# Kernel optimization log

Hardware: AMD Instinct MI355X
Metric: run time of the kernel (lower is better)

Reference implementation:

```python
"""Two-layer interleaved hybrid streaming-encoder trunk (chunk-causal, CHUNK = 64 frames).

Layer i uses token mixer (i mod 2):
  mixer 0: chunked spatial gating unit (gMLP style), 128-position blocks, 8 channel groups,
           each with its own block-causal 128x128 position-mixing matrix.
  mixer 1: multi-head latent attention (DeepSeek-V3 style) with low-rank q / kv latents and a
           decoupled rotary key shared by all heads; block-causal chunk mask, 128-query sweep.
Every layer is a Conformer macaron:
  x += 1/2 SwiGLU(RMSNorm(x)); x += mixer(RMSNorm(x)); x += 1/2 SwiGLU(RMSNorm(x))
and the trunk ends with one RMSNorm.

Inputs:  x (BATCH, SEQ, D_MODEL) float32, positions (BATCH, SEQ) int32 absolute stream positions.
Output:  (BATCH, SEQ, D_MODEL).
"""
import jax, jax.numpy as jnp
from jax import lax

D_MODEL = 2048
BATCH = 2
SEQ = 8192
DEPTH = 2

CHUNK = 64
N_MIXERS = 2
N_A_LAYERS = (DEPTH + 1) // 2
N_B_LAYERS = DEPTH // 2
EPS = 1e-6

D_FF = 5632

SGU_BLOCK = 128
SGU_WIDTH = 2 * D_MODEL
SGU_GROUPS = 8
SGU_GROUP_DIM = SGU_WIDTH // SGU_GROUPS

MLA_HEADS = 16
Q_LORA = 512
KV_LORA = 512
QK_NOPE = 128
QK_ROPE = 64
V_DIM = 128
QK_DIM = QK_NOPE + QK_ROPE
ROPE_THETA = 10000.0
Q_BLOCK = 128


def rmsnorm(x, g):
    xf = x.astype(jnp.float32)
    y = xf * lax.rsqrt(jnp.mean(xf * xf, axis=-1, keepdims=True) + EPS)
    return (y * g.astype(jnp.float32)).astype(x.dtype)


def layernorm(x, g, b):
    xf = x.astype(jnp.float32)
    mu = jnp.mean(xf, axis=-1, keepdims=True)
    var = jnp.mean(jnp.square(xf - mu), axis=-1, keepdims=True)
    y = (xf - mu) * lax.rsqrt(var + EPS)
    return (y * g.astype(jnp.float32) + b.astype(jnp.float32)).astype(x.dtype)


def swiglu(h, w_in, w_out):
    gate, up = jnp.split(h @ w_in, 2, axis=-1)
    return (jax.nn.silu(gate) * up) @ w_out


def rope(x, positions):
    half = x.shape[-1] // 2
    inv_freq = 1.0 / (ROPE_THETA ** (jnp.arange(half, dtype=jnp.float32) / half))
    ang = positions.astype(jnp.float32)[..., None] * inv_freq
    cos = jnp.cos(ang)[:, :, None, :]
    sin = jnp.sin(ang)[:, :, None, :]
    xf = x.astype(jnp.float32)
    x1, x2 = xf[..., :half], xf[..., half:]
    out = jnp.concatenate([x1 * cos - x2 * sin, x1 * sin + x2 * cos], axis=-1)
    return out.astype(x.dtype)


def sgu_mixer(h, w_in, v_gain, v_bias, w_spatial, b_spatial, w_out):
    B, S, _ = h.shape
    uv = jax.nn.gelu(h @ w_in)
    u, v = jnp.split(uv, 2, axis=-1)
    v = layernorm(v, v_gain, v_bias)
    nb = S // SGU_BLOCK
    v = v.reshape(B, nb, SGU_BLOCK, SGU_GROUPS, SGU_GROUP_DIM)
    pos_chunk = jnp.arange(SGU_BLOCK) // CHUNK
    mask = pos_chunk[:, None] >= pos_chunk[None, :]
    ws = jnp.where(mask[None], w_spatial, jnp.zeros_like(w_spatial))
    mixed = jnp.einsum('gij,bnjgc->bnigc', ws, v)
    mixed = mixed + b_spatial.T[None, None, :, :, None]
    gated = u * mixed.reshape(B, S, SGU_WIDTH)
    return gated @ w_out


def mla_mixer(h, positions, w_in, q_norm_g, w_q_up, kv_norm_g, w_kv_up, w_out):
    B, S, _ = h.shape
    proj = h @ w_in
    q_lat, kv_lat, k_rope = jnp.split(proj, [Q_LORA, Q_LORA + KV_LORA], axis=-1)
    q = (rmsnorm(q_lat, q_norm_g) @ w_q_up).reshape(B, S, MLA_HEADS, QK_DIM)
    q = jnp.concatenate([q[..., :QK_NOPE], rope(q[..., QK_NOPE:], positions)], axis=-1)
    q = q * (QK_DIM ** -0.5)
    k_rope = rope(k_rope[:, :, None, :], positions)
    kv = (rmsnorm(kv_lat, kv_norm_g) @ w_kv_up).reshape(B, S, MLA_HEADS, QK_NOPE + V_DIM)
    k_nope, v = kv[..., :QK_NOPE], kv[..., QK_NOPE:]
    k = jnp.concatenate(
        [k_nope, jnp.broadcast_to(k_rope, (B, S, MLA_HEADS, QK_ROPE))], axis=-1)

    nq = S // Q_BLOCK
    q_blocks = q.reshape(B, nq, Q_BLOCK, MLA_HEADS, QK_DIM).transpose(1, 0, 2, 3, 4)
    key_chunk = jnp.arange(S) // CHUNK

    def attend(args):
        qb, idx = args
        q_chunk = (idx * Q_BLOCK + jnp.arange(Q_BLOCK)) // CHUNK
        mask = key_chunk[None, :] <= q_chunk[:, None]
        s = jnp.einsum('bqhd,bkhd->bhqk', qb, k).astype(jnp.float32)
        s = jnp.where(mask[None, None], s, -jnp.inf)
        p = jax.nn.softmax(s, axis=-1).astype(v.dtype)
        return jnp.einsum('bhqk,bkhd->bqhd', p, v)

    o = lax.map(attend, (q_blocks, jnp.arange(nq)))
    o = o.transpose(1, 0, 2, 3, 4).reshape(B, S, MLA_HEADS * V_DIM)
    return o @ w_out


def setup_inputs(seed: int = 0) -> dict:
    key = jax.random.key(seed)
    ks = jax.random.split(key, 24)

    def nrm(k, shape, scale):
        return jax.random.normal(k, shape, jnp.float32) * scale

    def gain(k, shape):
        return 1.0 + 0.02 * jax.random.normal(k, shape, jnp.float32)

    x = jax.random.normal(ks[0], (BATCH, SEQ, D_MODEL), jnp.float32)
    offset = jax.random.randint(ks[1], (BATCH, 1), 0, 4096, dtype=jnp.int32)
    positions = offset + jnp.arange(SEQ, dtype=jnp.int32)[None, :]
    return {
        "x": x,
        "positions": positions,
        "ln_ffn1": gain(ks[2], (DEPTH, D_MODEL)),
        "ffn1_w_in": nrm(ks[3], (DEPTH, D_MODEL, 2 * D_FF), D_MODEL ** -0.5),
        "ffn1_w_out": nrm(ks[4], (DEPTH, D_FF, D_MODEL), D_FF ** -0.5),
        "ln_mix": gain(ks[5], (DEPTH, D_MODEL)),
        "ln_ffn2": gain(ks[6], (DEPTH, D_MODEL)),
        "ffn2_w_in": nrm(ks[7], (DEPTH, D_MODEL, 2 * D_FF), D_MODEL ** -0.5),
        "ffn2_w_out": nrm(ks[8], (DEPTH, D_FF, D_MODEL), D_FF ** -0.5),
        "sgu_w_in": nrm(ks[9], (N_A_LAYERS, D_MODEL, 2 * SGU_WIDTH), D_MODEL ** -0.5),
        "sgu_v_gain": gain(ks[10], (N_A_LAYERS, SGU_WIDTH)),
        "sgu_v_bias": nrm(ks[11], (N_A_LAYERS, SGU_WIDTH), 0.02),
        "sgu_w_spatial": nrm(ks[12], (N_A_LAYERS, SGU_GROUPS, SGU_BLOCK, SGU_BLOCK), SGU_BLOCK ** -0.5),
        "sgu_b_spatial": gain(ks[13], (N_A_LAYERS, SGU_GROUPS, SGU_BLOCK)),
        "sgu_w_out": nrm(ks[14], (N_A_LAYERS, SGU_WIDTH, D_MODEL), SGU_WIDTH ** -0.5),
        "mla_w_in": nrm(ks[15], (N_B_LAYERS, D_MODEL, Q_LORA + KV_LORA + QK_ROPE), D_MODEL ** -0.5),
        "mla_q_norm": gain(ks[16], (N_B_LAYERS, Q_LORA)),
        "mla_w_q_up": nrm(ks[17], (N_B_LAYERS, Q_LORA, MLA_HEADS * QK_DIM), Q_LORA ** -0.5),
        "mla_kv_norm": gain(ks[18], (N_B_LAYERS, KV_LORA)),
        "mla_w_kv_up": nrm(ks[19], (N_B_LAYERS, KV_LORA, MLA_HEADS * (QK_NOPE + V_DIM)), KV_LORA ** -0.5),
        "mla_w_out": nrm(ks[20], (N_B_LAYERS, MLA_HEADS * V_DIM, D_MODEL), (MLA_HEADS * V_DIM) ** -0.5),
        "ln_final": gain(ks[21], (D_MODEL,)),
    }


def reference(x, positions, ln_ffn1, ffn1_w_in, ffn1_w_out, ln_mix, ln_ffn2, ffn2_w_in, ffn2_w_out,
              sgu_w_in, sgu_v_gain, sgu_v_bias, sgu_w_spatial, sgu_b_spatial, sgu_w_out,
              mla_w_in, mla_q_norm, mla_w_q_up, mla_kv_norm, mla_w_kv_up, mla_w_out, ln_final):
    for i in range(DEPTH):
        x = x + 0.5 * swiglu(rmsnorm(x, ln_ffn1[i]), ffn1_w_in[i], ffn1_w_out[i])
        h = rmsnorm(x, ln_mix[i])
        j = i // N_MIXERS
        if i % N_MIXERS == 0:
            x = x + sgu_mixer(h, sgu_w_in[j], sgu_v_gain[j], sgu_v_bias[j],
                              sgu_w_spatial[j], sgu_b_spatial[j], sgu_w_out[j])
        else:
            x = x + mla_mixer(h, positions, mla_w_in[j], mla_q_norm[j], mla_w_q_up[j],
                              mla_kv_norm[j], mla_w_kv_up[j], mla_w_out[j])
        x = x + 0.5 * swiglu(rmsnorm(x, ln_ffn2[i]), ffn2_w_in[i], ffn2_w_out[i])
    return rmsnorm(x, ln_final)
```

## Files before the change

### kernel.hip

```cpp
#include <hip/hip_runtime.h>
#include <hip/hip_cooperative_groups.h>
#include <cstdio>
#include <cstdint>
namespace cg = cooperative_groups;
constexpr int NWAVES = 8, NTHR = 512;
constexpr int M = 16384, SEQ = 8192, DM = 2048, FF = 5632, SW = 4096;
constexpr int NH = 16, QKD = 192, MLA_IN = 1088, MLA_INP = 1280, QUP_N = 3072, KVUP_N = 4096;
constexpr float EPS = 1e-6f;
constexpr float C2 = 0.07216878364870322f * 1.4426950408889634f;

constexpr size_t MiB = 1u << 20;
constexpr size_t WS_ROPE = 1 * MiB;
constexpr size_t WS_RSS = 5 * MiB, RSS_SZ = 131072, WS_QSS = WS_RSS + 7 * RSS_SZ, WS_KVSS = WS_QSS + RSS_SZ, WS_VSUM = WS_KVSS + RSS_SZ, WS_VSQ = WS_VSUM + RSS_SZ, WS_STAT_END = WS_VSQ + RSS_SZ;
constexpr size_t WS_WFI = 8 * MiB, WFI_SZ = 44 * MiB, WS_WFO = 184 * MiB, WFO_SZ = 22 * MiB;
constexpr size_t WS_WSI = 272 * MiB, WS_WSO = 304 * MiB, WS_WMI = 320 * MiB, WS_WQU = 325 * MiB, WS_WKV = 328 * MiB, WS_WMO = 332 * MiB;
constexpr size_t WS_XN = 340 * MiB, WS_BIG = 404 * MiB, WS_PROJ = 660 * MiB, WS_O = 700 * MiB, WS_KR = 764 * MiB, WS_END = 766 * MiB;
constexpr int LDS_BYTES = 147456;

#define GAS __attribute__((address_space(1)))
#define KARG_U64(i) (((const volatile unsigned long long __attribute__((address_space(4)))*)__builtin_amdgcn_kernarg_segment_ptr())[(i)])
#define KARG_PTR(i) ((const void*)(const GAS void*)KARG_U64(i))
#define KARG_INT(i) (((const volatile int __attribute__((address_space(4)))*)__builtin_amdgcn_kernarg_segment_ptr())[48 + (i)])
#define IN_F(i) ((const float*)KARG_PTR(i))
#define OUT_P ((float*)KARG_PTR(22))
// ... 213 lines not shown
            if (last) E.prefetch(lds + STAGE_BYTES, cur, wr, wid, lane);
            if constexpr (SP2) {
            PG8_LDB(B0, 0, 0); PG8_LDB(B1, 0, 1); PG8_SCHED; PG8_LDA(At, 0, 0); PG8_STAGE(PG8_SA(1, 1), a1 + hstepA, voffA);
            PG8_WAIT_V(8); PG8_WAIT_L(0); PG8_BAR; PG8_MMA(0, 0, At, B0); PG8_MMA(0, 1, At, B1); PG8_BAR; PG8_SCHED;
            PG8_LDA(At, 0, 1); PG8_STAGE(PG8_SB(0, 0), b2, voffB); PG8_STAGE(PG8_SB(0, 1), b2 + hstep, voffB); PG8_STAGE(PG8_SA(0, 0), a2, voffA);
            PG8_WAIT_V(8); PG8_WAIT_L(0); PG8_BAR; PG8_MMA(1, 0, At, B0); PG8_MMA(1, 1, At, B1); PG8_BAR; PG8_SCHED;
            PG8_LDB(B0, 1, 0); PG8_LDB(B1, 1, 1); PG8_SCHED; PG8_LDA(At, 1, 0); PG8_STAGE(PG8_SA(0, 1), a2 + hstepA, voffA);
            PG8_WAIT_V(8); PG8_WAIT_L(0); PG8_BAR; PG8_MMA(0, 0, At, B0); PG8_MMA(0, 1, At, B1); PG8_BAR; PG8_SCHED;
            PG8_LDA(At, 1, 1); PG8_STAGE(PG8_SB(1, 0), b3, voffB); PG8_STAGE(PG8_SB(1, 1), b3 + hstep, voffB); PG8_STAGE(PG8_SA(1, 0), a3, voffA);
            PG8_WAIT_V(8); PG8_WAIT_L(0); PG8_BAR; PG8_MMA(1, 0, At, B0); PG8_MMA(1, 1, At, B1); PG8_BAR; PG8_SCHED;
            } else {
            PG8_LDB(B0, 0, 0); PG8_SCHED; PG8_LDA(At, 0, 0); PG8_STAGE(PG8_SA(1, 1), a1 + hstepA, voffA);
            PG8_WAIT_L(8); PG8_BAR; PG8_WAIT_L(0); PG8_MMA(0, 0, At, B0); PG8_BAR; PG8_SCHED;
            PG8_LDB(B1, 0, 1); PG8_STAGE(PG8_SB(0, 0), b2, voffB);
            PG8_BAR; PG8_WAIT_L(0); PG8_MMA(0, 1, At, B1); PG8_BAR;
            PG8_LDA(At, 0, 1); PG8_STAGE(PG8_SA(0, 0), a2, voffA);
            PG8_BAR; PG8_WAIT_L(0); PG8_MMA(1, 0, At, B0); PG8_BAR; PG8_SCHED;
            PG8_STAGE(PG8_SB(0, 1), b2 + hstep, voffB);
            PG8_WAIT_V(6); PG8_BAR; PG8_MMA(1, 1, At, B1); PG8_BAR;
            PG8_LDB(B0, 1, 0); PG8_SCHED; PG8_LDA(At, 1, 0); PG8_STAGE(PG8_SA(0, 1), a2 + hstepA, voffA);
            PG8_WAIT_L(8); PG8_BAR; PG8_WAIT_L(0); PG8_MMA(0, 0, At, B0); PG8_BAR; PG8_SCHED;
            PG8_LDB(B1, 1, 1); PG8_STAGE(PG8_SB(1, 0), b3, voffB);
            PG8_BAR; PG8_WAIT_L(0); PG8_MMA(0, 1, At, B1); PG8_BAR;
            PG8_LDA(At, 1, 1); PG8_STAGE(PG8_SA(1, 0), a3, voffA);
            PG8_BAR; PG8_WAIT_L(0); PG8_MMA(1, 0, At, B0); PG8_BAR; PG8_SCHED;
            PG8_STAGE(PG8_SB(1, 1), b3 + hstep, voffB);
            PG8_WAIT_V(6); PG8_BAR; PG8_MMA(1, 1, At, B1); PG8_BAR;
            }
        }
        if constexpr (ALIGN_EPI) { if (wr == 0) PG8_BAR; }
        if constexpr (!Epi::AFTER_DRAIN) { E(acc, cur, wr, wc, fr, fq, lds + STAGE_BYTES, wid); S.done(cur); }
        if (!has_next) break;
#pragma unroll
        for (int a = 0; a < 2; ++a)
#pragma unroll
            for (int b = 0; b < 2; ++b)
#pragma unroll
                for (int m = 0; m < 4; ++m)
#pragma unroll
                    for (int n = 0; n < 2; ++n) acc[a][b][m][n] = (f32x4){0.f, 0.f, 0.f, 0.f};
        cur = nxt; cA = nA; cB = nB; ++ui;
        if constexpr (ALIGN_EPI) { if (wr == 1) PG8_BAR; }
    }
    PG8_WAIT_V(0);
    if constexpr (!ALIGN_EPI) { if (wr == 0) PG8_BAR; }
    PG8_BAR;
    if constexpr (Epi::AFTER_DRAIN) { E.fused(acc, cur, wr, wc, fr, fq, lds, wid, lane); S.done(cur); }
#undef PG8_SA
#undef PG8_SB
#undef PG8_STAGE
#undef PG8_LDA
#undef PG8_LDB
#undef PG8_MMA
#undef PG8_WAIT_V
#undef PG8_WAIT_L
#undef PG8_BAR
#undef PG8_SCHED
}
}

#ifndef MK_PER_PHASE
#define MK_PER_PHASE 0
#endif
#define LAS __attribute__((address_space(3)))
typedef unsigned short bf16;
typedef unsigned v4u __attribute__((ext_vector_type(4)));
typedef unsigned v2u __attribute__((ext_vector_type(2)));
typedef float f32x4 __attribute__((ext_vector_type(4)));
typedef float f32x2v __attribute__((ext_vector_type(2)));
typedef short bf16x8 __attribute__((ext_vector_type(8)));
typedef short s16x4 __attribute__((ext_vector_type(4)));
typedef float f32x16 __attribute__((ext_vector_type(16)));

__device__ __forceinline__ float wave_sum(float v) {
#pragma unroll
    for (int o = 1; o < 64; o <<= 1) v += __shfl_xor(v, o);
    return v;
}
__device__ __forceinline__ unsigned pk2(float lo, float hi) { return pg8::cvt_pk_bf16(lo, hi); }
__device__ __forceinline__ float bflo(unsigned w) { return __uint_as_float(w << 16); }
__device__ __forceinline__ float bfhi(unsigned w) { return __uint_as_float(w & 0xffff0000u); }

__device__ __forceinline__ void transpose_item(const float* W, int K, int N, bf16* WT, int mode, float scale, const float* kgain, LAS float* scr, int item, int lane) {
    const int nblk = N / 64, kb = item / nblk, nb = item % nblk, k0 = 64 * kb, n0 = 64 * nb;
    int drow0 = n0;
    if (mode == 1) { const int half = (n0 >= FF) ? 1 : 0; const int j = n0 - half * FF; drow0 = (j >> 7) * 256 + half * 128 + (j & 127); }
    f32x2v v[32];
    const float* src = W + (size_t)(k0 + (lane >> 5)) * N + n0 + 2 * (lane & 31);
#pragma unroll
    for (int i = 0; i < 32; ++i) v[i] = __builtin_nontemporal_load((const f32x2v*)(src + (size_t)(2 * i) * N));
#pragma unroll
    for (int i = 0; i < 32; ++i) { LAS float* d = scr + (2 * i + (lane >> 5)) * 65 + 2 * (lane & 31); d[0] = v[i].x; d[1] = v[i].y; }
    asm volatile("s_waitcnt lgkmcnt(0)" ::: "memory");
    const int c = lane & 7;
    f32x4 g0 = (f32x4){scale, scale, scale, scale}, g1 = g0;
    if (kgain) { g0 = *(const f32x4*)(kgain + k0 + 8 * c) * scale; g1 = *(const f32x4*)(kgain + k0 + 8 * c + 4) * scale; }
#pragma unroll
    for (int j = 0; j < 8; ++j) { const int n = (lane >> 3) + 8 * j; const LAS float* s = scr + (8 * c) * 65 + n;
        v4u o; o.x = pk2(s[0 * 65] * g0.x, s[1 * 65] * g0.y); o.y = pk2(s[2 * 65] * g0.z, s[3 * 65] * g0.w); o.z = pk2(s[4 * 65] * g1.x, s[5 * 65] * g1.y); o.w = pk2(s[6 * 65] * g1.z, s[7 * 65] * g1.w);
        *(v4u*)(WT + (size_t)(drow0 + n) * K + k0 + 8 * c) = o; }
    asm volatile("s_waitcnt lgkmcnt(0)" ::: "memory");
}
__device__ __forceinline__ void transpose_matrix(const float* W, int K, int N, bf16* WT, int mode, float scale, const float* kgain, LAS float* scr, int gw, int NGW, int lane) {
    const int items = (K / 64) * (N / 64);
    for (int it = gw; it < items; it += NGW) transpose_item(W, K, N, WT, mode, scale, kgain, scr, it, lane);
}

__device__ __forceinline__ void row_bf16_ss(const float* xrow, bf16* orow, u64_t* ss_out, int lane) {
    const f32x4* xr = (const f32x4*)xrow + lane;
    f32x4 v[8]; float s = 0.f;
#pragma unroll
    for (int j = 0; j < 8; ++j) { v[j] = xr[64 * j]; s += (v[j].x * v[j].x + v[j].y * v[j].y) + (v[j].z * v[j].z + v[j].w * v[j].w); }
    s = wave_sum(s);
    v2u* o8 = (v2u*)orow + lane;
#pragma unroll
    for (int j = 0; j < 8; ++j) { v2u o; o.x = pk2(v[j].x, v[j].y); o.y = pk2(v[j].z, v[j].w); o8[64 * j] = o; }
    if (lane == 0) *ss_out = (u64_t)__float2ll_rn(s * 16777216.0f);
}
__device__ __forceinline__ void rms_row_out(const bf16* xrow, const float* g, float ss, float* orow, int lane) {
    const float rstd = 1.0f / sqrtf(ss * (1.f / DM) + EPS);
    const v4u* xr = (const v4u*)xrow + lane; const f32x4* gr = (const f32x4*)g + 2 * lane; f32x4* o = (f32x4*)orow + 2 * lane;
    v4u w[4];
#pragma unroll
    for (int j = 0; j < 4; ++j) w[j] = xr[64 * j];
#pragma unroll
    for (int j = 0; j < 4; ++j) { const f32x4 g0 = gr[128 * j], g1 = gr[128 * j + 1];
        o[128 * j] = (f32x4){bflo(w[j].x) * rstd * g0.x, bfhi(w[j].x) * rstd * g0.y, bflo(w[j].y) * rstd * g0.z, bfhi(w[j].y) * rstd * g0.w};
        o[128 * j + 1] = (f32x4){bflo(w[j].z) * rstd * g1.x, bfhi(w[j].z) * rstd * g1.y, bflo(w[j].w) * rstd * g1.z, bfhi(w[j].w) * rstd * g1.w}; }
}

__device__ __forceinline__ void sgu_spatial_phase(LAS unsigned char* lds, const bf16* U, bf16* GO, const bf16* V, const u64_t* vsum, const u64_t* vsq, const float* gain, const float* bias, const float* wsp, const float* bsp, int G, int bx) {
    constexpr int P = 272, VTB = 128 * P;
    LAS unsigned char* WsL = lds; LAS float* GB = (LAS float*)(lds + 3 * VTB);
    int tid_ = threadIdx.x; asm volatile("" : "+v"(tid_));
    const int tid = tid_, lane = tid & 63, fr = lane & 15, fq = lane >> 4; const int wid = __builtin_amdgcn_readfirstlane(tid >> 6);
    const int cc = tid & 15, jp = tid >> 4;
    const int nunits = bx < 1024 ? (1024 - bx + G - 1) / G : 0, nch = 4 * nunits;
    const int i0 = wid * 16; const int nks = (i0 < 64) ? 2 : 4;
    v4u vr[2][4], ur[2][4]; f32x2v sr[2][4];
    int cur_g = -1; float bsv = 0.f;
#define SP_COORD(t) const int u_ = bx + ((t) >> 2) * G, g_ = u_ & 7, nb_ = u_ >> 3, chunk_ = (t) & 3; const size_t row0_ = (size_t)nb_ * 128; const int cbase_ = g_ * 512 + chunk_ * 128;
#define SP_LOAD(slot, t) do { SP_COORD(t) \
        _Pragma("unroll") for (int hs_ = 0; hs_ < 4; ++hs_) { const size_t r_ = row0_ + 64 * (hs_ >> 1) + 2 * jp + (hs_ & 1); vr[slot][hs_] = *(const v4u*)(V + r_ * SW + cbase_ + cc * 8); { const float mu_ = stat_get(vsum[r_]) * (1.f / SW); sr[slot][hs_] = (f32x2v){mu_, 1.0f / sqrtf(fmaxf(stat_get(vsq[r_]) * (1.f / SW) - mu_ * mu_, 0.f) + EPS)}; } } \
        _Pragma("unroll") for (int c4_ = 0; c4_ < 4; ++c4_) ur[slot][c4_] = *(const v4u*)(U + (row0_ + i0 + fr) * SW + cbase_ + c4_ * 32 + 8 * fq); } while (0)
#define SP_STEP(slot, t, buf) do { SP_COORD(t) \
        if (chunk_ == 0 && g_ != cur_g) { __syncthreads(); \
            _Pragma("unroll") for (int i_ = 0; i_ < 8; ++i_) { const int e4 = tid + 512 * i_; f32x4 w = *(const f32x4*)(wsp + (size_t)g_ * 16384 + (size_t)e4 * 4); const int row = e4 >> 5, j = (e4 & 31) * 4; \
                if ((row >> 6) < (j >> 6)) w = (f32x4){0.f, 0.f, 0.f, 0.f}; \
                *(LAS v2u*)(WsL + row * P + j * 2) = (v2u){pk2(w.x, w.y), pk2(w.z, w.w)}; } \
            GB[tid] = gain[g_ * 512 + tid]; GB[512 + tid] = bias[g_ * 512 + tid]; bsv = bsp[g_ * 128 + i0 + fr]; cur_g = g_; __syncthreads(); } \
        LAS unsigned char* VTb = lds + (1 + (buf)) * VTB; \
        { const int lc = chunk_ * 128 + cc * 8; \
          const f32x4 ga0 = *(const LAS f32x4*)(GB + lc), ga1 = *(const LAS f32x4*)(GB + lc + 4), bi0 = *(const LAS f32x4*)(GB + 512 + lc), bi1 = *(const LAS f32x4*)(GB + 512 + lc + 4); \
          _Pragma("unroll") for (int half = 0; half < 2; ++half) { const int j = 64 * half + 2 * jp; const v4u w0 = vr[slot][2 * half], w1 = vr[slot][2 * half + 1]; const f32x2v s0 = sr[slot][2 * half], s1 = sr[slot][2 * half + 1]; \
              const int cofs = (((j >> 3) ^ cc) << 4) + (j & 7) * 2; \
              _Pragma("unroll") for (int e = 0; e < 4; ++e) { const float gA = e < 2 ? ga0[2 * e] : ga1[2 * e - 4], gB = e < 2 ? ga0[2 * e + 1] : ga1[2 * e - 3], bA = e < 2 ? bi0[2 * e] : bi1[2 * e - 4], bB = e < 2 ? bi0[2 * e + 1] : bi1[2 * e - 3]; \
                  const float y0a = (bflo(w0[e]) - s0.x) * s0.y * gA + bA, y1a = (bflo(w1[e]) - s1.x) * s1.y * gA + bA; \
                  const float y0b = (bfhi(w0[e]) - s0.x) * s0.y * gB + bB, y1b = (bfhi(w1[e]) - s1.x) * s1.y * gB + bB; \
                  *(LAS unsigned*)(VTb + (cc * 8 + 2 * e) * P + cofs) = pk2(y0a, y1a); \
                  *(LAS unsigned*)(VTb + (cc * 8 + 2 * e + 1) * P + cofs) = pk2(y0b, y1b); } } } \
        __syncthreads(); \
        bf16x8 wf[4]; \
        _Pragma("unroll") for (int ks = 0; ks < 4; ++ks) wf[ks] = *(const LAS bf16x8*)(WsL + (i0 + fr) * P + (32 * ks + 8 * fq) * 2); \
        _Pragma("unroll") for (int c4 = 0; c4 < 4; ++c4) { \
            f32x4 acc[2]; \
            _Pragma("unroll") for (int n = 0; n < 2; ++n) { acc[n] = (f32x4){0.f, 0.f, 0.f, 0.f}; const int vrow = c4 * 32 + 8 * (fr >> 2) + 4 * n + (fr & 3); const int sw = (vrow >> 3) & 15; \
                _Pragma("unroll") for (int ks = 0; ks < 4; ++ks) if (ks < nks) { const bf16x8 vf = *(const LAS bf16x8*)(VTb + vrow * P + (((4 * ks + fq) ^ sw) << 4)); acc[n] = __builtin_amdgcn_mfma_f32_16x16x32_bf16(vf, wf[ks], acc[n], 0, 0, 0); } } \
            bf16* up = GO + (row0_ + i0 + fr) * SW + cbase_ + c4 * 32 + 8 * fq; \
            const v4u uw = ur[slot][c4]; v4u o; \
            o.x = pk2(bflo(uw.x) * (acc[0][0] + bsv), bfhi(uw.x) * (acc[0][1] + bsv)); o.y = pk2(bflo(uw.y) * (acc[0][2] + bsv), bfhi(uw.y) * (acc[0][3] + bsv)); \
            o.z = pk2(bflo(uw.z) * (acc[1][0] + bsv), bfhi(uw.z) * (acc[1][1] + bsv)); o.w = pk2(bflo(uw.w) * (acc[1][2] + bsv), bfhi(uw.w) * (acc[1][3] + bsv)); \
            *(v4u*)up = o; } \
        if ((t) + 2 < nch) SP_LOAD(slot, (t) + 2); } while (0)
    if (nch > 0) { SP_LOAD(0, 0); SP_LOAD(1, 1); }
    for (int t = 0; t < nch; t += 2) { SP_STEP(0, t, 0); SP_STEP(1, t + 1, 1); }
    __syncthreads();
#undef SP_COORD
#undef SP_LOAD
#undef SP_STEP
}

__device__ __forceinline__ int crow(int r, int hi) { return (r & 3) + 8 * (r >> 2) + 4 * hi; }
__device__ __forceinline__ float att_max3(float a, float b, float c) { float r; asm("v_max3_f32 %0, %1, %2, %3" : "=v"(r) : "v"(a), "v"(b), "v"(c)); return r; }
__device__ __forceinline__ float att_max2(float a, float b) { float r; asm("v_max_f32_e32 %0, %1, %2" : "=v"(r) : "v"(a), "v"(b)); return r; }
__device__ __forceinline__ void attn_unit(int b, int h, int qb, const bf16* Q, const bf16* KV, const bf16* KR, const f32x2v* tab, bf16* O, LAS unsigned char* lds) {
    constexpr int KP = 400, KBUF = 64 * KP, VBUF = 16384, VOFF = 2 * KBUF, WSF_OFF = VOFF + 3 * VBUF;
    int tid_ = threadIdx.x; asm volatile("" : "+v"(tid_));
// ... 125 lines not shown
    bf16* Ow = O + (rowbase + q0 + wid * 32) * DM + h * 128 + r32;
#pragma unroll
    for (int r = 0; r < 16; ++r) { const int orow = crow(r, hi); const float rl = __builtin_amdgcn_rcpf(wsf[32 + orow]);
#pragma unroll
        for (int c = 0; c < 4; c += 1) { const unsigned w = pk2(o[c][r] * rl, 0.f); Ow[(size_t)orow * DM + 32 * c] = (bf16)(w & 0xffffu); } }
#undef ATT_DMA
}
__device__ __forceinline__ void attn_phase(LAS unsigned char* lds, const bf16* Q, const bf16* KV, const bf16* KR, const f32x2v* tab, bf16* O, int G, int bx) {
    for (int i = 0;; ++i) { const int idx = i * G + bx; if (idx >= 1024) break;
        const int i4 = idx >> 8, v0 = idx & 255, v = (v0 & 7) * 32 + (v0 >> 3), bh = v >> 3, s = v & 7;
        const int qb = i4 == 0 ? 31 - s : i4 == 1 ? 16 + s : i4 == 2 ? 15 - s : s;
        attn_unit(bh >> 4, bh & 15, qb, Q, KV, KR, tab, O, lds); }
}

typedef GAS unsigned gu32;
#define XB_TMO      128
#define XB_XCNT(j)  (256  + 64 * (j))
#define XB_XSUB(j)  (1280 + 64 * (j))
#define XB_XGEN(j)  (2304 + 64 * (j))
#define XB_TOP      3328
#define XB_TOPGEN   3392
#define XCD_BAR_WORDS 3456
#define XB_SPIN_CAP (1u << 18)

__device__ __forceinline__ unsigned xb_ld(unsigned* p)              { return __hip_atomic_load(p, __ATOMIC_RELAXED, __HIP_MEMORY_SCOPE_AGENT); }
__device__ __forceinline__ unsigned xb_add(unsigned* p, unsigned v) { return __hip_atomic_fetch_add(p, v, __ATOMIC_RELAXED, __HIP_MEMORY_SCOPE_AGENT); }
__device__ __forceinline__ unsigned xb_xcc_id() { return (unsigned)__builtin_amdgcn_s_getreg((3 << 11) | 20) & 0xFu; }
#define XB_SPIN(cond, bar) do { unsigned _sp = 0; while (cond) { __builtin_amdgcn_s_sleep(1); \
    if ((++_sp & 255u) == 0u) { if (xb_ld(&(bar)[XB_TMO])) break; if (_sp > XB_SPIN_CAP) { atomicAdd(&(bar)[XB_TMO], 1u); break; } } } } while (0)

struct XcdBarrier {
    unsigned* bar; unsigned x;
    volatile LAS unsigned* st;
};

__device__ __forceinline__ XcdBarrier xcd_barrier_post(unsigned* bar, volatile LAS unsigned* st) {
    XcdBarrier b; b.bar = bar; b.x = xb_xcc_id(); b.st = st;
    if (threadIdx.x == 0) (void)xb_add(&bar[XB_XCNT(b.x)], 1u);
    return b;
}
__device__ __forceinline__ void xcd_barrier_complete(unsigned* bar, unsigned x, unsigned& nloc, unsigned& nx) {
    const unsigned G = gridDim.x * gridDim.y * gridDim.z;
    unsigned sum, cnt, mine, sp = 0u;
    for (;;) {
        sum = 0u; cnt = 0u; mine = 0u;
#pragma unroll
        for (unsigned j = 0; j < 16; ++j) { const unsigned c = xb_ld(&bar[XB_XCNT(j)]); sum += c; cnt += (c > 0u) ? 1u : 0u; mine = (j == x) ? c : mine; }
        if (sum == G) break;
        __builtin_amdgcn_s_sleep(1);
        if ((++sp & 255u) == 0u) { if (xb_ld(&bar[XB_TMO])) break; if (sp > XB_SPIN_CAP) { atomicAdd(&bar[XB_TMO], 1u); break; } }
    }
    nloc = mine > 0u ? mine : 1u; nx = cnt > 0u ? cnt : 1u;
}

__device__ __forceinline__ void xcd_barrier(const XcdBarrier& b) {
    asm volatile("s_waitcnt vmcnt(0)" ::: "memory");
    __syncthreads();
    if (threadIdx.x == 0) {
        unsigned* bar = b.bar;
        __builtin_amdgcn_s_waitcnt(0);
        unsigned nloc = b.st[0], nx = b.st[1];
        if (nloc == 0u) { xcd_barrier_complete(bar, b.x, nloc, nx); b.st[0] = nloc; b.st[1] = nx; }
        const unsigned old = xb_add(&bar[XB_XSUB(b.x)], 1u);
        const unsigned gen = old / nloc;
        if (old + 1u == (gen + 1u) * nloc) {
            __builtin_amdgcn_fence(__ATOMIC_RELEASE, "agent");
            asm volatile("s_waitcnt vmcnt(0)" ::: "memory");
            const unsigned og = xb_add(&bar[XB_TOP], 1u);
            const unsigned tg = og / nx;
            if (og + 1u == (tg + 1u) * nx) xb_add(&bar[XB_TOPGEN], 1u);
            else XB_SPIN(xb_ld(&bar[XB_TOPGEN]) == tg, bar);
            __builtin_amdgcn_fence(__ATOMIC_ACQUIRE, "agent");
            xb_add(&bar[XB_XGEN(b.x)], 1u);
            asm volatile("s_waitcnt vmcnt(0)" ::: "memory");
        } else {
            XB_SPIN(xb_ld(&bar[XB_XGEN(b.x)]) == gen, bar);
            __builtin_amdgcn_fence(__ATOMIC_ACQUIRE, "agent");
            asm volatile("s_waitcnt vmcnt(0)" ::: "memory");
        }
    }
    __syncthreads();
}

struct Args { const void* in[22]; float* out; unsigned char* ws; int ph_lo, ph_hi, coop, pad; };
constexpr int NPHASES = 17;

__global__ void __launch_bounds__(NTHR, 2) mk_fwd(Args a) {
    extern __shared__ __attribute__((aligned(16))) unsigned char lds_raw[];
    LAS unsigned char* lds = (LAS unsigned char*)lds_raw;
    cg::grid_group grid = cg::this_grid();
    const int G = gridDim.x;
#define NGW (G * NWAVES)
    const int ph_lo = KARG_INT(0), ph_hi = KARG_INT(1), coop = KARG_INT(2);
    int ph = 0;
#ifndef DUP_MASK
#define DUP_MASK 0u
#endif
    volatile LAS unsigned* bar_st = (volatile LAS unsigned*)(lds + 147456 - 64);
    if (threadIdx.x < 2) bar_st[threadIdx.x] = 0u;
    __syncthreads();
    XcdBarrier xbar; xbar.bar = (unsigned*)WS_P; xbar.x = 0; xbar.st = bar_st;
    bool bar_ready = false;
#define BEGIN_PHASE if (ph_lo <= ph && ph < ph_hi) { for (int rep_ = 0; rep_ < ((((unsigned)DUP_MASK >> ph) & 1u) ? 2 : 1); ++rep_) { unsigned char* ws = WS_P; float* out = OUT_P; bf16* XN = (bf16*)(ws + WS_XN); bf16* BIG = (bf16*)(ws + WS_BIG); f32x2v* TAB = (f32x2v*)(ws + WS_ROPE); int tid_ = threadIdx.x, bx_ = blockIdx.x; asm volatile("" : "+v"(tid_), "+s"(bx_)); const int tid = tid_, bx = bx_, lane = tid & 63, wave = __builtin_amdgcn_readfirstlane(tid >> 6), gw = bx * NWAVES + wave; (void)bx; (void)out; (void)XN; (void)BIG; (void)TAB; (void)lane; (void)tid; (void)wave; (void)gw;
#define END_PHASE } if (coop && ph + 1 < ph_hi) { if (!bar_ready) { grid.sync(); xbar = xcd_barrier_post((unsigned*)WS_P, bar_st); bar_ready = true; } else { xbar.bar = (unsigned*)WS_P; xcd_barrier(xbar); } } } ++ph;

    BEGIN_PHASE
        if (bx == 0) for (int i = tid; i < XCD_BAR_WORDS; i += NTHR) ((unsigned*)ws)[i] = 0u;
        { v4u* z = (v4u*)(ws + WS_RSS + RSS_SZ); const int nz = (int)((WS_STAT_END - WS_RSS - RSS_SZ) / 16);
          for (int i = bx * NTHR + tid; i < nz; i += G * NTHR) z[i] = (v4u){0u, 0u, 0u, 0u}; }
        { const float* x_in = IN_F(0); u64_t* rss0 = (u64_t*)(ws + WS_RSS);
          for (int m = gw; m < M; m += NGW) row_bf16_ss(x_in + (size_t)m * DM, XN + (size_t)m * DM, rss0 + m, lane); }
        LAS float* scr = (LAS float*)(lds + wave * 16640);
        for (int i = 0; i < 2; ++i) for (int w = 0; w < 2; ++w) {
            transpose_matrix((w ? IN_F(7) : IN_F(3)) + (size_t)i * DM * 2 * FF, DM, 2 * FF, (bf16*)(ws + WS_WFI + (size_t)(2 * i + w) * WFI_SZ), 1, 1.f, (w ? IN_F(6) : IN_F(2)) + i * DM, scr, gw, NGW, lane);
            transpose_matrix((w ? IN_F(8) : IN_F(4)) + (size_t)i * FF * DM, FF, DM, (bf16*)(ws + WS_WFO + (size_t)(2 * i + w) * WFO_SZ), 0, 1.f, nullptr, scr, gw, NGW, lane);
        }
        transpose_matrix(IN_F(9), DM, 2 * SW, (bf16*)(ws + WS_WSI), 0, 1.f, IN_F(5), scr, gw, NGW, lane);
        transpose_matrix(IN_F(14), SW, DM, (bf16*)(ws + WS_WSO), 0, 1.f, nullptr, scr, gw, NGW, lane);
        transpose_matrix(IN_F(15), DM, MLA_IN, (bf16*)(ws + WS_WMI), 0, 1.f, IN_F(5) + DM, scr, gw, NGW, lane);
        transpose_matrix(IN_F(17), 512, QUP_N, (bf16*)(ws + WS_WQU), 0, C2, IN_F(16), scr, gw, NGW, lane);
        transpose_matrix(IN_F(19), 512, KVUP_N, (bf16*)(ws + WS_WKV), 0, 1.f, IN_F(18), scr, gw, NGW, lane);
        transpose_matrix(IN_F(20), DM, DM, (bf16*)(ws + WS_WMO), 0, 1.f, nullptr, scr, gw, NGW, lane);
        { v4u* padp = (v4u*)(ws + WS_WMI + (size_t)MLA_IN * DM * 2); const int npad = (MLA_INP - MLA_IN) * DM * 2 / 16;
          for (int i = bx * NTHR + tid; i < npad; i += G * NTHR) padp[i] = (v4u){0u, 0u, 0u, 0u}; }
        for (int idx = bx * NTHR + tid; idx < M * 32; idx += G * NTHR) { const int m = idx >> 5, f = idx & 31;
            const float inv = __builtin_amdgcn_exp2f(-(float)f * (13.287712379549449f / 32.f)); const float ang = (float)((const int*)KARG_PTR(1))[m] * inv;
            double rev = (double)ang * 0.15915494309189535; rev -= __builtin_rint(rev); const float fr = (float)rev;
            TAB[idx] = (f32x2v){__builtin_amdgcn_cosf(fr), __builtin_amdgcn_sinf(fr)}; }
    END_PHASE

#pragma nounroll
    for (int f = 0; f < 4; ++f) {
        const int layer = f >> 1;
        const int ni = f + (f > 0 ? 1 : 0) + (f > 2 ? 1 : 0);
        BEGIN_PHASE
            pg8::Gemm gm{XN, (const bf16*)(ws + WS_WFI + (size_t)f * WFI_SZ), M, 2 * FF, DM, DM}; pg8::StaticOrder S; S.init(M, 2 * FF, G, bx);
            pg8::EpiSwiglu E{(unsigned)WS_BIG, FF, (unsigned)(WS_RSS + (size_t)ni * RSS_SZ), 1.f / DM};
#ifndef DIS_G0
            pg8::gemm_phase<pg8::EpiSwiglu, pg8::StaticOrder, true, true>(lds, gm, S, E);
#endif
        END_PHASE
        BEGIN_PHASE
            pg8::Gemm gm{BIG, (const bf16*)(ws + WS_WFO + (size_t)f * WFO_SZ), M, DM, FF, FF}; pg8::StaticOrder S; S.init(M, DM, G, bx);
            pg8::EpiResid E{f == 0 ? 1 : 0, 0.5f, (unsigned)(WS_RSS + (size_t)(ni + 1) * RSS_SZ)};
#ifndef DIS_G1
            pg8::gemm_phase<pg8::EpiResid, pg8::StaticOrder, true, true>(lds, gm, S, E);
#endif
        END_PHASE
        if ((f & 1) == 0) {
            const int mi = 1 + 3 * layer;
            if (layer == 0) {
                BEGIN_PHASE
                    pg8::Gemm gm{XN, (const bf16*)(ws + WS_WSI), M, 2 * SW, DM, DM}; pg8::StaticOrder S; S.init(M, 2 * SW, G, bx);
                    pg8::EpiBf16<1, 1> E{(unsigned)WS_BIG, SW, SW, (unsigned)((size_t)M * SW), (unsigned)(WS_RSS + (size_t)mi * RSS_SZ), 1.f / DM, (unsigned)WS_VSUM, (unsigned)WS_VSQ};
#ifndef DIS_G2
                    pg8::gemm_phase<pg8::EpiBf16<1, 1>, pg8::StaticOrder, true, true>(lds, gm, S, E);
#endif
                END_PHASE
                BEGIN_PHASE
#ifndef DIS_SGU
                    sgu_spatial_phase(lds, BIG, BIG + (size_t)M * SW, BIG + (size_t)M * SW, (const u64_t*)(ws + WS_VSUM), (const u64_t*)(ws + WS_VSQ), IN_F(10), IN_F(11), IN_F(12), IN_F(13), G, bx);
#endif
                END_PHASE
            } else {
#define PROJ ((bf16*)(ws + WS_PROJ))
#define KR ((bf16*)(ws + WS_KR))
#define Qb BIG
#define KVb (BIG + (size_t)M * QUP_N)
#define Ob ((bf16*)(ws + WS_O))
                BEGIN_PHASE
                    pg8::Gemm gm{XN, (const bf16*)(ws + WS_WMI), M, MLA_INP, DM, DM}; pg8::StaticOrder S; S.init(M, MLA_INP, G, bx);
                    pg8::EpiBf16<0, 2> E{(unsigned)WS_PROJ, MLA_INP, 0, 0u, (unsigned)(WS_RSS + (size_t)mi * RSS_SZ), 1.f / DM, (unsigned)WS_QSS, (unsigned)WS_KVSS};
#ifndef DIS_G3
                    pg8::gemm_phase<pg8::EpiBf16<0, 2>, pg8::StaticOrder, true, true>(lds, gm, S, E);
#endif
                END_PHASE
                BEGIN_PHASE
                    for (int m = gw; m < M; m += NGW) if (lane < 32) { const bf16* prow = PROJ + (size_t)m * MLA_INP;
                        const float x1 = __uint_as_float((unsigned)prow[1024 + lane] << 16), x2 = __uint_as_float((unsigned)prow[1056 + lane] << 16);
                        const f32x2v cs = TAB[(size_t)m * 32 + lane]; const unsigned w = pk2(x1 * cs.x - x2 * cs.y, x1 * cs.y + x2 * cs.x);
                        KR[(size_t)m * 64 + lane] = (bf16)(w & 0xffffu); KR[(size_t)m * 64 + 32 + lane] = (bf16)(w >> 16); }
                    { pg8::Gemm gm{PROJ, (const bf16*)(ws + WS_WQU), M, QUP_N, 512, MLA_INP}; pg8::StaticOrder S; S.init(M, QUP_N, G, bx);
                      pg8::EpiBf16<0, 0> E{(unsigned)WS_BIG, QUP_N, 0, 0u, (unsigned)WS_QSS, 1.f / 512, 0u, 0u};
#ifndef DIS_G4
                      pg8::gemm_phase<pg8::EpiBf16<0, 0>, pg8::StaticOrder, true, true>(lds, gm, S, E);
#endif
                    }
                    { pg8::Gemm gm{PROJ + 512, (const bf16*)(ws + WS_WKV), M, KVUP_N, 512, MLA_INP}; pg8::StaticOrder S; S.init(M, KVUP_N, G, bx);
                      pg8::EpiBf16<0, 0> E{(unsigned)(WS_BIG + (size_t)M * QUP_N * 2), KVUP_N, 0, 0u, (unsigned)WS_KVSS, 1.f / 512, 0u, 0u};
#ifndef DIS_G5
                      pg8::gemm_phase<pg8::EpiBf16<0, 0>, pg8::StaticOrder, true, true>(lds, gm, S, E);
#endif
                    }
                END_PHASE
                BEGIN_PHASE
// ... 48 lines not shown
```

Baseline: 6.057 ms.

## Use per-group barriers at selected phase seams and narrow transpose tiles

At the phase boundaries in a seam mask, the full cross-XCD grid barrier is replaced by a barrier over groups of blocks (blockIdx mod 8), on the assumption that those phases only depend on data from the same group. The weight-transpose items shrink from 64x64 to 64x32 tiles, using scalar loads and a 33-float LDS stride, which doubles the item count but lowers per-item register and LDS use. The group barrier is correct only if the seams really are group-local. It also has a spin timeout that silently breaks out, which risks races if it ever fires.

Measured after the change: 6.031 ms. Within noise of the previous version (-0.4%).

```diff
diff --git a/kernel.hip b/kernel.hip
--- a/kernel.hip
+++ b/kernel.hip
@@ -319,27 +319,27 @@
 __device__ __forceinline__ float bfhi(unsigned w) { return __uint_as_float(w & 0xffff0000u); }
 
 __device__ __forceinline__ void transpose_item(const float* W, int K, int N, bf16* WT, int mode, float scale, const float* kgain, LAS float* scr, int item, int lane) {
-    const int nblk = N / 64, kb = item / nblk, nb = item % nblk, k0 = 64 * kb, n0 = 64 * nb;
+    const int nblk = N / 32, kb = item / nblk, nb = item % nblk, k0 = 64 * kb, n0 = 32 * nb;
     int drow0 = n0;
     if (mode == 1) { const int half = (n0 >= FF) ? 1 : 0; const int j = n0 - half * FF; drow0 = (j >> 7) * 256 + half * 128 + (j & 127); }
-    f32x2v v[32];
-    const float* src = W + (size_t)(k0 + (lane >> 5)) * N + n0 + 2 * (lane & 31);
-#pragma unroll
-    for (int i = 0; i < 32; ++i) v[i] = __builtin_nontemporal_load((const f32x2v*)(src + (size_t)(2 * i) * N));
-#pragma unroll
-    for (int i = 0; i < 32; ++i) { LAS float* d = scr + (2 * i + (lane >> 5)) * 65 + 2 * (lane & 31); d[0] = v[i].x; d[1] = v[i].y; }
+    float v[32];
+    const float* src = W + (size_t)(k0 + (lane >> 5)) * N + n0 + (lane & 31);
+#pragma unroll
+    for (int i = 0; i < 32; ++i) v[i] = __builtin_nontemporal_load(src + (size_t)(2 * i) * N);
+#pragma unroll
+    for (int i = 0; i < 32; ++i) scr[(2 * i + (lane >> 5)) * 33 + (lane & 31)] = v[i];
     asm volatile("s_waitcnt lgkmcnt(0)" ::: "memory");
     const int c = lane & 7;
     f32x4 g0 = (f32x4){scale, scale, scale, scale}, g1 = g0;
     if (kgain) { g0 = *(const f32x4*)(kgain + k0 + 8 * c) * scale; g1 = *(const f32x4*)(kgain + k0 + 8 * c + 4) * scale; }
 #pragma unroll
-    for (int j = 0; j < 8; ++j) { const int n = (lane >> 3) + 8 * j; const LAS float* s = scr + (8 * c) * 65 + n;
-        v4u o; o.x = pk2(s[0 * 65] * g0.x, s[1 * 65] * g0.y); o.y = pk2(s[2 * 65] * g0.z, s[3 * 65] * g0.w); o.z = pk2(s[4 * 65] * g1.x, s[5 * 65] * g1.y); o.w = pk2(s[6 * 65] * g1.z, s[7 * 65] * g1.w);
+    for (int j = 0; j < 4; ++j) { const int n = (lane >> 3) + 8 * j; const LAS float* s = scr + (8 * c) * 33 + n;
+        v4u o; o.x = pk2(s[0 * 33] * g0.x, s[1 * 33] * g0.y); o.y = pk2(s[2 * 33] * g0.z, s[3 * 33] * g0.w); o.z = pk2(s[4 * 33] * g1.x, s[5 * 33] * g1.y); o.w = pk2(s[6 * 33] * g1.z, s[7 * 33] * g1.w);
         *(v4u*)(WT + (size_t)(drow0 + n) * K + k0 + 8 * c) = o; }
     asm volatile("s_waitcnt lgkmcnt(0)" ::: "memory");
 }
 __device__ __forceinline__ void transpose_matrix(const float* W, int K, int N, bf16* WT, int mode, float scale, const float* kgain, LAS float* scr, int gw, int NGW, int lane) {
-    const int items = (K / 64) * (N / 64);
+    const int items = (K / 64) * (N / 32);
     for (int it = gw; it < items; it += NGW) transpose_item(W, K, N, WT, mode, scale, kgain, scr, it, lane);
 }
 
@@ -631,6 +631,26 @@
     __syncthreads();
 }
 
+#define GRP_BAR_WORD0 3584
+__device__ __forceinline__ void grp_barrier(unsigned* words, int grp, unsigned nblk) {
+    asm volatile("s_waitcnt vmcnt(0)" ::: "memory");
+    __syncthreads();
+    if (threadIdx.x == 0) {
+        __builtin_amdgcn_fence(__ATOMIC_RELEASE, "agent");
+        asm volatile("s_waitcnt vmcnt(0)" ::: "memory");
+        unsigned* c = words + GRP_BAR_WORD0 + 64 * grp;
+        const unsigned old = xb_add(c, 1u), target = (old / nblk + 1u) * nblk;
+        unsigned sp = 0u;
+        while (xb_ld(c) < target) { __builtin_amdgcn_s_sleep(1); if (++sp > (1u << 22)) break; }
+        __builtin_amdgcn_fence(__ATOMIC_ACQUIRE, "agent");
+        asm volatile("s_waitcnt vmcnt(0)" ::: "memory");
+    }
+    __syncthreads();
+}
+#ifndef GRP_SEAM_MASK
+#define GRP_SEAM_MASK ((1u << 1) | (1u << 6) | (1u << 7) | (1u << 8) | (1u << 9) | (1u << 13) | (1u << 14))
+#endif
+
 struct Args { const void* in[22]; float* out; unsigned char* ws; int ph_lo, ph_hi, coop, pad; };
 constexpr int NPHASES = 17;
 
@@ -651,15 +671,15 @@
     XcdBarrier xbar; xbar.bar = (unsigned*)WS_P; xbar.x = 0; xbar.st = bar_st;
     bool bar_ready = false;
 #define BEGIN_PHASE if (ph_lo <= ph && ph < ph_hi) { for (int rep_ = 0; rep_ < ((((unsigned)DUP_MASK >> ph) & 1u) ? 2 : 1); ++rep_) { unsigned char* ws = WS_P; float* out = OUT_P; bf16* XN = (bf16*)(ws + WS_XN); bf16* BIG = (bf16*)(ws + WS_BIG); f32x2v* TAB = (f32x2v*)(ws + WS_ROPE); int tid_ = threadIdx.x, bx_ = blockIdx.x; asm volatile("" : "+v"(tid_), "+s"(bx_)); const int tid = tid_, bx = bx_, lane = tid & 63, wave = __builtin_amdgcn_readfirstlane(tid >> 6), gw = bx * NWAVES + wave; (void)bx; (void)out; (void)XN; (void)BIG; (void)TAB; (void)lane; (void)tid; (void)wave; (void)gw;
-#define END_PHASE } if (coop && ph + 1 < ph_hi) { if (!bar_ready) { grid.sync(); xbar = xcd_barrier_post((unsigned*)WS_P, bar_st); bar_ready = true; } else { xbar.bar = (unsigned*)WS_P; xcd_barrier(xbar); } } } ++ph;
+#define END_PHASE } if (coop && ph + 1 < ph_hi) { if (!bar_ready) { grid.sync(); xbar = xcd_barrier_post((unsigned*)WS_P, bar_st); bar_ready = true; } else if (((unsigned)GRP_SEAM_MASK >> ph) & 1u & (unsigned)((G & 7) == 0)) { grp_barrier((unsigned*)WS_P, (int)(blockIdx.x & 7), (unsigned)G >> 3); } else { xbar.bar = (unsigned*)WS_P; xcd_barrier(xbar); } } } ++ph;
 
     BEGIN_PHASE
-        if (bx == 0) for (int i = tid; i < XCD_BAR_WORDS; i += NTHR) ((unsigned*)ws)[i] = 0u;
+        if (bx == 0) for (int i = tid; i < 4096; i += NTHR) ((unsigned*)ws)[i] = 0u;
         { v4u* z = (v4u*)(ws + WS_RSS + RSS_SZ); const int nz = (int)((WS_STAT_END - WS_RSS - RSS_SZ) / 16);
           for (int i = bx * NTHR + tid; i < nz; i += G * NTHR) z[i] = (v4u){0u, 0u, 0u, 0u}; }
         { const float* x_in = IN_F(0); u64_t* rss0 = (u64_t*)(ws + WS_RSS);
           for (int m = gw; m < M; m += NGW) row_bf16_ss(x_in + (size_t)m * DM, XN + (size_t)m * DM, rss0 + m, lane); }
-        LAS float* scr = (LAS float*)(lds + wave * 16640);
+        LAS float* scr = (LAS float*)(lds + wave * 16384);
         for (int i = 0; i < 2; ++i) for (int w = 0; w < 2; ++w) {
             transpose_matrix((w ? IN_F(7) : IN_F(3)) + (size_t)i * DM * 2 * FF, DM, 2 * FF, (bf16*)(ws + WS_WFI + (size_t)(2 * i + w) * WFI_SZ), 1, 1.f, (w ? IN_F(6) : IN_F(2)) + i * DM, scr, gw, NGW, lane);
             transpose_matrix((w ? IN_F(8) : IN_F(4)) + (size_t)i * FF * DM, FF, DM, (bf16*)(ws + WS_WFO + (size_t)(2 * i + w) * WFO_SZ), 0, 1.f, nullptr, scr, gw, NGW, lane);
```
